# Optimization experiments

Measured on AMD Instinct MI355X. Metric: run time of the kernel, lower is better.

The kernel has to match this reference:

```python
import math
import jax, jax.numpy as jnp
from jax import lax
import numpy as np

D_MODEL = 1024
BATCH = 8
SEQ = 8192
DEPTH = 2

CTX_LEN = 256
GRID_W = 64
EPS = 1e-6
ROPE_BASE = 10000.0
Q_BLOCK = 128
f32 = jnp.float32

H_A = 4
DH_A = 64
DV_A = 2 * DH_A
A_W = H_A * DV_A
H_B = 4
DH_B = 128
B_W = H_B * DH_B
GDN_CHUNK = 64
CONV_K = 5
H_C = 8
DH_C = 128
WIN_R = 8
WIN_C = 16
MIX_ODD = H_C * DH_C

MIX_EVEN = A_W + B_W
EVEN_IN = 3 * A_W + 4 * B_W + 4 * H_B
EVEN_CUTS = [A_W, 2 * A_W, 3 * A_W, 3 * A_W + 3 * B_W, 3 * A_W + 4 * B_W]
FF_HIDDEN = ((8 * D_MODEL // 3 + 255) // 256) * 256
N_EVEN = (DEPTH + 1) // 2
N_ODD = DEPTH // 2


def rms_norm(x, gain):
    xf = x.astype(f32)
    y = xf * lax.rsqrt(jnp.mean(xf * xf, axis=-1, keepdims=True) + EPS)
    return (y * gain.astype(f32)).astype(x.dtype)


def l2_norm(x):
    return x * lax.rsqrt(jnp.sum(x * x, axis=-1, keepdims=True) + EPS)


def heads(t, n):
    b, l, _ = t.shape
    return t.reshape(b, l, n, -1).transpose(0, 2, 1, 3)


def merge_heads(t):
    b, h, l, d = t.shape
    return t.transpose(0, 2, 1, 3).reshape(b, l, h * d)


def axial_rope(l, dim):
    n_freq = dim // 4
    inv = ROPE_BASE ** (-jnp.arange(n_freq, dtype=f32) / n_freq)
    t = jnp.arange(l)
    row = (t // GRID_W).astype(f32)
    col = (t % GRID_W).astype(f32)
    ang = jnp.concatenate([row[:, None] * inv, col[:, None] * inv], axis=-1)
    return jnp.cos(ang), jnp.sin(ang)


def apply_rope(x, cos, sin):
    xf = x.astype(f32).reshape(*x.shape[:-1], x.shape[-1] // 2, 2)
    x0, x1 = xf[..., 0], xf[..., 1]
    out = jnp.stack([x0 * cos - x1 * sin, x0 * sin + x1 * cos], axis=-1)
    return out.reshape(x.shape).astype(x.dtype)


def softmax_attention(q, k, v):
    s = jnp.einsum('bhqd,bhkd->bhqk', q, k).astype(f32) * (q.shape[-1] ** -0.5)
    return jnp.einsum('bhqk,bhkd->bhqd', jax.nn.softmax(s, axis=-1).astype(v.dtype), v)


def over_query_blocks(fn, qs):
    b, h, l, _ = qs[0].shape
    nb = l // Q_BLOCK
    blocked = tuple(jnp.moveaxis(t.reshape(b, h, nb, Q_BLOCK, t.shape[-1]), 2, 0) for t in qs)
    out = lax.map(lambda qq: fn(*qq), blocked)
    return jnp.moveaxis(out, 0, 2).reshape(b, h, l, out.shape[-1])


def diff_core(q1, q2, k1, k2, v, lam):
    scale = DH_A ** -0.5
    p1 = jax.nn.softmax(jnp.einsum('bhqd,bhkd->bhqk', q1, k1).astype(f32) * scale, axis=-1)
    p2 = jax.nn.softmax(jnp.einsum('bhqd,bhkd->bhqk', q2, k2).astype(f32) * scale, axis=-1)
    return jnp.einsum('bhqk,bhkd->bhqd', (p1 - lam * p2).astype(v.dtype), v)


def diff_attention(q, k, v, qc, kc, vc, qk_gain, lam_vec, subln, lam_init, cos, sin, ctx_out):
    lv = lam_vec.astype(f32)
    lam = jnp.exp(jnp.sum(lv[0] * lv[1])) - jnp.exp(jnp.sum(lv[2] * lv[3])) + lam_init

    def split_maps(t, gain, rope):
        t = heads(t, H_A)
        b, h, l, _ = t.shape
        t = rms_norm(t.reshape(b, h, l, 2, DH_A), gain)
        t1, t2 = t[..., 0, :], t[..., 1, :]
        if rope:
            t1, t2 = apply_rope(t1, cos, sin), apply_rope(t2, cos, sin)
        return t1, t2

    q1, q2 = split_maps(q, qk_gain[0], True)
    k1, k2 = split_maps(k, qk_gain[1], True)
    k1c, k2c = split_maps(kc, qk_gain[1], False)
    vh, vch = heads(v, H_A), heads(vc, H_A)
    k1a = jnp.concatenate([k1c, k1], axis=2)
    k2a = jnp.concatenate([k2c, k2], axis=2)
    va = jnp.concatenate([vch, vh], axis=2)
    o = over_query_blocks(lambda a, b_: diff_core(a, b_, k1a, k2a, va, lam), (q1, q2))

    def post(t):
        return merge_heads(rms_norm(t, subln) * (1.0 - lam_init))

    oc = None
    if ctx_out:
        q1c, q2c = split_maps(qc, qk_gain[0], False)
        oc = post(diff_core(q1c, q2c, k1c, k2c, vch, lam))
    return post(o), oc


def short_conv(t, w):
    c = t.shape[-1]
    y = lax.conv_general_dilated(t, w[:, None, :].astype(t.dtype), window_strides=(1,),
                                 padding=[(CONV_K // 2, CONV_K // 2)],
                                 dimension_numbers=('NWC', 'WIO', 'NWC'), feature_group_count=c)
    return jax.nn.silu(y)


def gdn_inputs(qkv, gates, conv_w, a_log, dt_bias):
    y = short_conv(qkv, conv_w).astype(f32)
    q, k, v = jnp.split(y, 3, axis=-1)
    q = l2_norm(heads(q, H_B)) * (DH_B ** -0.5)
    k = l2_norm(heads(k, H_B))
    v = heads(v, H_B)
    b, l, _ = gates.shape
    g = gates.astype(f32).transpose(0, 2, 1)
    beta = jax.nn.sigmoid(g[:, :2 * H_B]).reshape(b, 2, H_B, l)
    a = g[:, 2 * H_B:].reshape(b, 2, H_B, l)
    log_alpha = -jnp.exp(a_log.astype(f32))[None, :, :, None] * jax.nn.softplus(a + dt_bias.astype(f32)[None, :, :, None])
    return q, k, v, log_alpha, beta


def gated_delta_chunked(q, k, v, log_a, beta, s0):
    b, h, l, dk = q.shape
    dv = v.shape[-1]
    n = l // GDN_CHUNK
    rs = lambda t: t.reshape(b, h, n, GDN_CHUNK, *t.shape[3:])
    q, k, v, log_a, beta = rs(q), rs(k), rs(v), rs(log_a), rs(beta)
    g = jnp.cumsum(log_a, axis=-1)
    idx = jnp.arange(GDN_CHUNK)
    causal = idx[:, None] >= idx[None, :]
    strict = idx[:, None] > idx[None, :]
    decay = jnp.exp(jnp.where(causal, g[..., :, None] - g[..., None, :], -jnp.inf))
    kk = jnp.einsum('bhncd,bhnsd->bhncs', k, k)
    lmat = jnp.where(strict, beta[..., :, None] * decay * kk, 0.0)
    rhs = jnp.concatenate([beta[..., None] * v, (beta * jnp.exp(g))[..., None] * k], axis=-1)
    sol = lax.linalg.triangular_solve(jnp.eye(GDN_CHUNK, dtype=f32) + lmat, rhs,
                                      left_side=True, lower=True, unit_diagonal=True)
    u0, w = sol[..., :dv], sol[..., dv:]
    aqk = jnp.einsum('bhncd,bhnsd->bhncs', q, k) * decay
    qg = q * jnp.exp(g)[..., None]
    kg = k * jnp.exp(g[..., -1:] - g)[..., None]
    gl = jnp.exp(g[..., -1])

    def step(s, inp):
        u0_c, w_c, aqk_c, qg_c, kg_c, gl_c = inp
        u = u0_c - w_c @ s
        o = qg_c @ s + aqk_c @ u
        s = gl_c[..., None, None] * s + jnp.swapaxes(kg_c, -1, -2) @ u
        return s, o

    xs = tuple(jnp.moveaxis(t, 2, 0) for t in (u0, w, aqk, qg, kg, gl))
    s_fin, o = lax.scan(step, s0, xs)
    return jnp.moveaxis(o, 0, 2).reshape(b, h, l, dv), s_fin


def bidirectional_delta(lat, ctx):
    q, k, v, la, be = lat
    qc, kc, vc, lac, bec = ctx
    s0 = jnp.zeros((q.shape[0], H_B, DH_B, DH_B), f32)
    fl = lambda t: jnp.flip(t, axis=2)
    oc_f, s_f = gated_delta_chunked(qc, kc, vc, lac[:, 0], bec[:, 0], s0)
    oc_b, s_b = gated_delta_chunked(fl(qc), fl(kc), fl(vc), fl(lac[:, 1]), fl(bec[:, 1]), s0)
    o_f, _ = gated_delta_chunked(q, k, v, la[:, 0], be[:, 0], s_f)
    o_b, _ = gated_delta_chunked(fl(q), fl(k), fl(v), fl(la[:, 1]), fl(be[:, 1]), s_b)
    return o_f + fl(o_b), oc_f + fl(oc_b)


def gated_deltanet(qkv, gate, gates, qkv_c, gate_c, gates_c, conv_w, a_log, dt_bias, gain, ctx_out):
    lat = gdn_inputs(qkv, gates, conv_w, a_log, dt_bias)
    ctxi = gdn_inputs(qkv_c, gates_c, conv_w, a_log, dt_bias)
    o_lat, o_ctx = bidirectional_delta(lat, ctxi)

    def post(o, gg):
        b, l, _ = gg.shape
        o = rms_norm(o.transpose(0, 2, 1, 3), gain) * jax.nn.silu(gg.astype(f32).reshape(b, l, H_B, DH_B))
        return o.reshape(b, l, B_W).astype(gg.dtype)

    return post(o_lat, gate), (post(o_ctx, gate_c) if ctx_out else None)


def even_mixer(h, hc, w_in, w_out, qk_gain, lam_vec, subln, lam_init, conv_w, a_log, dt_bias,
               gdn_gain, cos, sin, ctx_out):
    qa, ka, va, qkv_b, g_b, gates_b = jnp.split(h @ w_in, EVEN_CUTS, axis=-1)
    qac, kac, vac, qkv_bc, g_bc, gates_bc = jnp.split(hc @ w_in, EVEN_CUTS, axis=-1)
    a_lat, a_ctx = diff_attention(qa, ka, va, qac, kac, vac, qk_gain, lam_vec, subln, lam_init,
                                  cos, sin, ctx_out)
    b_lat, b_ctx = gated_deltanet(qkv_b, g_b, gates_b, qkv_bc, g_bc, gates_bc, conv_w, a_log,
                                  dt_bias, gdn_gain, ctx_out)
    out = jnp.concatenate([a_lat, b_lat], axis=-1) @ w_out
    out_c = jnp.concatenate([a_ctx, b_ctx], axis=-1) @ w_out if ctx_out else None
    return out, out_c


def neighbourhood_attention(q, k, v, k_ctx, v_ctx, rpb):
    b, h, l, d = q.shape
    rows = l // GRID_W
    wr = min(WIN_R, rows)
    scale = d ** -0.5
    grid = lambda t: t.reshape(b, h, rows, GRID_W, d)
    qg, kg, vg = grid(q), grid(k), grid(v)
    cols = np.arange(GRID_W)
    c_start = np.clip(cols - WIN_C // 2, 0, GRID_W - WIN_C)
    col_mask = (cols[None, :] >= c_start[:, None]) & (cols[None, :] < c_start[:, None] + WIN_C)
    dc_idx = np.clip(cols[None, :] - cols[:, None] + WIN_C - 1, 0, 2 * WIN_C - 2)
    rpb_c = rpb[:, :, dc_idx]

    def row_block(r):
        r_start = jnp.clip(r - wr // 2, 0, rows - wr)
        q_r = lax.dynamic_index_in_dim(qg, r, axis=2, keepdims=False)
        k_b = lax.dynamic_slice_in_dim(kg, r_start, wr, axis=2)
        v_b = lax.dynamic_slice_in_dim(vg, r_start, wr, axis=2)
        dr_idx = r_start + jnp.arange(wr) - r + WIN_R - 1
        bias = jnp.take(rpb_c, dr_idx, axis=1).transpose(0, 2, 1, 3)
        s_lat = jnp.einsum('bhqd,bhrkd->bhqrk', q_r, k_b).astype(f32) * scale + bias.astype(f32)
        s_lat = jnp.where(col_mask[:, None, :], s_lat, -jnp.inf).reshape(b, h, GRID_W, wr * GRID_W)
        s_ctx = jnp.einsum('bhqd,bhkd->bhqk', q_r, k_ctx).astype(f32) * scale
        p = jax.nn.softmax(jnp.concatenate([s_lat, s_ctx], axis=-1), axis=-1).astype(v.dtype)
        p_lat = p[..., :wr * GRID_W].reshape(b, h, GRID_W, wr, GRID_W)
        return (jnp.einsum('bhqrk,bhrkd->bhqd', p_lat, v_b)
                + jnp.einsum('bhqk,bhkd->bhqd', p[..., wr * GRID_W:], v_ctx))

    out = lax.map(row_block, jnp.arange(rows))
    return jnp.moveaxis(out, 0, 2).reshape(b, h, l, d)


def odd_mixer(h, hc, w_in, w_out, qk_gain, rpb, ctx_out):
    q, k, v = jnp.split(h @ w_in, 3, axis=-1)
    kc, vc = jnp.split(hc @ w_in[:, MIX_ODD:], 2, axis=-1)
    q, k, v = rms_norm(heads(q, H_C), qk_gain[0]), rms_norm(heads(k, H_C), qk_gain[1]), heads(v, H_C)
    kc, vc = rms_norm(heads(kc, H_C), qk_gain[1]), heads(vc, H_C)
    out = merge_heads(neighbourhood_attention(q, k, v, kc, vc, rpb)) @ w_out
    out_c = None
    if ctx_out:
# ... rest of the reference not shown
```

## Files before the change

kernel.hip:

```cpp
#include <hip/hip_runtime.h>
#include <hip/hip_cooperative_groups.h>
#include <cstdio>
#include <cstdint>
namespace cg = cooperative_groups;

#define LAS __attribute__((address_space(3)))
typedef unsigned short bf16_t;
typedef short bf16x8 __attribute__((ext_vector_type(8)));
typedef short s16x4 __attribute__((ext_vector_type(4)));
typedef float f32x4 __attribute__((ext_vector_type(4)));
typedef float f32x16 __attribute__((ext_vector_type(16)));
typedef unsigned u32x4 __attribute__((ext_vector_type(4)));
typedef unsigned u32x2 __attribute__((ext_vector_type(2)));

#ifndef N_LAUNCH_MODE
#define N_LAUNCH_MODE 1
#endif

constexpr int DM = 1024, NLAT = 65536, NCTX = 2048, MTOT = NLAT + NCTX, SEQ = 8192, CTXL = 256, FF = 2816;
constexpr int EV_N = 3600, EV_NP = 3840, OD_N = 3072;
constexpr int NCHUNKP = 64 * 132;
constexpr int NTHREADS = 512;
constexpr int LDS_BYTES = 135168;

constexpr size_t al256(size_t x) { return (x + 255) / 256 * 256; }
constexpr size_t WS_W_EVIN = 0;
constexpr size_t WS_W_EVOUT = WS_W_EVIN + al256((size_t)EV_NP * DM * 2);
constexpr size_t WS_W_ODIN = WS_W_EVOUT + al256((size_t)DM * DM * 2);
constexpr size_t WS_W_ODOUT = WS_W_ODIN + al256((size_t)OD_N * DM * 2);
constexpr size_t WS_W_FFIN = WS_W_ODOUT + al256((size_t)DM * DM * 2);
constexpr size_t WS_W_FFOUT = WS_W_FFIN + al256((size_t)2 * 2 * FF * DM * 2);
constexpr size_t WS_MOD = WS_W_FFOUT + al256((size_t)2 * DM * FF * 2);
constexpr size_t WS_H = WS_MOD + al256((size_t)2 * 9 * 6144 * 4);
constexpr size_t WS_PROJ = WS_H + al256((size_t)MTOT * DM * 2);
constexpr size_t WS_MIX = WS_PROJ + al256((size_t)MTOT * EV_NP * 2);
constexpr size_t WS_T = WS_MIX + al256((size_t)MTOT * DM * 2);
constexpr size_t WS_AQK = WS_T + al256((size_t)NCHUNKP * 4096 * 2);
constexpr size_t WS_GV = WS_AQK + al256((size_t)NCHUNKP * 4096 * 2);
constexpr size_t WS_BV = WS_GV + al256((size_t)NCHUNKP * 64 * 4);
constexpr size_t WS_GATES = WS_BV + al256((size_t)NCHUNKP * 64 * 4);
constexpr size_t WS_CTXRES = WS_GATES + al256((size_t)MTOT * 16 * 4);
constexpr size_t WS_END = WS_CTXRES + al256((size_t)NCTX * DM * 4);

struct Params {
    const float *x, *c, *ctx, *c_ctx, *ada_w, *ada_b, *norm_mix, *norm_ffn, *ffn_w_in, *ffn_w_out, *even_w_in, *even_w_out,
        *diff_qk_gain, *diff_lambda, *diff_subln, *gdn_conv, *gdn_a_log, *gdn_dt_bias, *gdn_norm, *odd_w_in, *odd_w_out, *na_qk_gain, *na_rpb;
    float* out; unsigned char* ws; int ph_lo, ph_hi;
};

__device__ __forceinline__ float bf2f(bf16_t b) { return __uint_as_float(((unsigned)b) << 16); }
__device__ __forceinline__ bf16_t f2bf(float f) { unsigned u = __float_as_uint(f); u += 0x7FFFu + ((u >> 16) & 1u); return (bf16_t)(u >> 16); }
__device__ __forceinline__ unsigned cvtpk(float lo, float hi) { unsigned r; asm volatile("v_cvt_pk_bf16_f32 %0, %1, %2" : "=v"(r) : "v"(lo), "v"(hi)); return r; }
__device__ __forceinline__ float siluf(float v) { return v / (1.f + __expf(-v)); }
__device__ __forceinline__ void unpack8(bf16x8 v, float* f) {
#pragma unroll
    for (int i = 0; i < 8; ++i) f[i] = bf2f((bf16_t)v[i]);
}
__device__ __forceinline__ bf16x8 pack8(const float* f) {
    u32x4 w = {cvtpk(f[0], f[1]), cvtpk(f[2], f[3]), cvtpk(f[4], f[5]), cvtpk(f[6], f[7])};
    return *reinterpret_cast<bf16x8*>(&w);
}

namespace pg8 {
constexpr int BM = 256, BK = 64, HALF = 128, HTB = HALF * BK * 2, STAGE_BYTES = 8 * HTB, NXCD = 8, WGM = 8;
__host__ __device__ __forceinline__ int lds_byte(int r, int c) { const int st = (r >> 4) * 2 + (c >> 5), rr = r & 15, cc = c & 31, ob = rr * 64 + cc * 2; return st * 1024 + (ob ^ (((ob >> 9) & 1) << 5)); }
// ... 178 lines not shown
template <int D0> __device__ __forceinline__ void pv_one(f32x16& od, int vb, bf16x8 pa0, bf16x8 pa1, bf16x8 pa2, bf16x8 pa3) {
    const s16x4 l0 = tr_read<v_rd_off(D0, 0, 0)>(vb), h0 = tr_read<v_rd_off(D0, 0, 1)>(vb), l1 = tr_read<v_rd_off(D0, 1, 0)>(vb), h1 = tr_read<v_rd_off(D0, 1, 1)>(vb);
    const s16x4 l2 = tr_read<v_rd_off(D0, 2, 0)>(vb), h2 = tr_read<v_rd_off(D0, 2, 1)>(vb), l3 = tr_read<v_rd_off(D0, 3, 0)>(vb), h3 = tr_read<v_rd_off(D0, 3, 1)>(vb);
    asm volatile("s_waitcnt lgkmcnt(0)" ::: "memory"); SBAR();
#define PK(L, H) (bf16x8){L[0], L[1], L[2], L[3], H[0], H[1], H[2], H[3]}
    od = __builtin_amdgcn_mfma_f32_32x32x16_bf16(pa0, PK(l0, h0), od, 0, 0, 0);
    od = __builtin_amdgcn_mfma_f32_32x32x16_bf16(pa1, PK(l1, h1), od, 0, 0, 0);
    od = __builtin_amdgcn_mfma_f32_32x32x16_bf16(pa2, PK(l2, h2), od, 0, 0, 0);
    od = __builtin_amdgcn_mfma_f32_32x32x16_bf16(pa3, PK(l3, h3), od, 0, 0, 0);
#undef PK
}
__device__ __forceinline__ void pv_d0(f32x16* o, int vb, bf16x8 pa0, bf16x8 pa1, bf16x8 pa2, bf16x8 pa3) {
    pv_one<0>(o[0], vb, pa0, pa1, pa2, pa3); pv_one<1>(o[1], vb, pa0, pa1, pa2, pa3); pv_one<2>(o[2], vb, pa0, pa1, pa2, pa3); pv_one<3>(o[3], vb, pa0, pa1, pa2, pa3);
}
#define PK4(P, BASE, OUT) do { unsigned a0 = cvtpk(P[BASE + 0], P[BASE + 1]), a1 = cvtpk(P[BASE + 2], P[BASE + 3]);   \
    unsigned b0 = cvtpk(P[BASE + 4], P[BASE + 5]), b1 = cvtpk(P[BASE + 6], P[BASE + 7]);                              \
    auto r0 = __builtin_amdgcn_permlane32_swap(a0, b0, false, false); auto r1 = __builtin_amdgcn_permlane32_swap(a1, b1, false, false); \
    u32x4 w = {r0[0], r1[0], r0[1], r1[1]}; OUT = *reinterpret_cast<bf16x8*>(&w); } while (0)
__device__ __forceinline__ float halfswap_add(float v) {
    auto rr = __builtin_amdgcn_permlane32_swap(__float_as_uint(v), __float_as_uint(v), false, false);
    return __uint_as_float(rr[0]) + __uint_as_float(rr[1]);
}

__device__ void ada_phase(const Params& p, unsigned char* lds) {
    float* sc = (float*)lds;
    float* red = (float*)(lds + 40960);
    float* mod = (float*)(p.ws + WS_MOD);
    const int tid = threadIdx.x;
    for (int j = blockIdx.x; j < 192; j += gridDim.x) {
        const int l = j / 96, n0 = (j % 96) * 64;
        for (int i = tid; i < 9 * 1024; i += NTHREADS) { const int r = i >> 10, k = i & 1023; const float v = r < 8 ? p.c[r * 1024 + k] : p.c_ctx[k]; sc[i] = v / (1.f + expf(-v)); }
        __syncthreads();
        const int col = tid & 63, ks = tid >> 6;
        float acc[9];
#pragma unroll
        for (int r = 0; r < 9; ++r) acc[r] = 0.f;
        const float* wp = p.ada_w + ((size_t)l * 1024 + ks * 128) * 6144 + n0 + col;
#pragma unroll 8
        for (int kk = 0; kk < 128; ++kk) { const float w = wp[(size_t)kk * 6144];
#pragma unroll
            for (int r = 0; r < 9; ++r) acc[r] += sc[r * 1024 + ks * 128 + kk] * w; }
#pragma unroll
        for (int r = 0; r < 9; ++r) red[(ks * 9 + r) * 64 + col] = acc[r];
        __syncthreads();
        for (int i = tid; i < 576; i += NTHREADS) { const int r = i >> 6, cc = i & 63; float s = p.ada_b[l * 6144 + n0 + cc];
            for (int k2 = 0; k2 < 8; ++k2) s += red[(k2 * 9 + r) * 64 + cc];
            mod[(size_t)(l * 9 + r) * 6144 + n0 + cc] = s; }
        __syncthreads();
    }
}
__device__ void wconv_phase(const Params& p, unsigned char* lds) {
    float* tl = (float*)lds;
    const int tid = threadIdx.x;
    const int T0 = 16 * 60, T1 = T0 + 16 * 16, T2 = T1 + 16 * 48, T3 = T2 + 16 * 16, T4 = T3 + 16 * 88, T5 = T4 + 16 * 88, T6 = T5 + 44 * 16, T7 = T6 + 44 * 16;
    for (int t = blockIdx.x; t < T7; t += gridDim.x) {
        const float* src; bf16_t* dst; int K, N, NP, mode = 0, tt;
        if (t < T0) { src = p.even_w_in; dst = (bf16_t*)(p.ws + WS_W_EVIN); K = 1024; N = EV_N; NP = EV_NP; tt = t; }
        else if (t < T1) { src = p.even_w_out; dst = (bf16_t*)(p.ws + WS_W_EVOUT); K = 1024; N = 1024; NP = 1024; tt = t - T0; }
        else if (t < T2) { src = p.odd_w_in; dst = (bf16_t*)(p.ws + WS_W_ODIN); K = 1024; N = OD_N; NP = OD_N; tt = t - T1; }
        else if (t < T3) { src = p.odd_w_out; dst = (bf16_t*)(p.ws + WS_W_ODOUT); K = 1024; N = 1024; NP = 1024; tt = t - T2; }
        else if (t < T4) { src = p.ffn_w_in; dst = (bf16_t*)(p.ws + WS_W_FFIN); K = 1024; N = 2 * FF; NP = 2 * FF; mode = 1; tt = t - T3; }
        else if (t < T5) { src = p.ffn_w_in + (size_t)1024 * 2 * FF; dst = (bf16_t*)(p.ws + WS_W_FFIN) + (size_t)2 * FF * 1024; K = 1024; N = 2 * FF; NP = 2 * FF; mode = 1; tt = t - T4; }
        else if (t < T6) { src = p.ffn_w_out; dst = (bf16_t*)(p.ws + WS_W_FFOUT); K = FF; N = 1024; NP = 1024; tt = t - T5; }
        else { src = p.ffn_w_out + (size_t)FF * 1024; dst = (bf16_t*)(p.ws + WS_W_FFOUT) + (size_t)1024 * FF; K = FF; N = 1024; NP = 1024; tt = t - T6; }
        const int nnt = NP / 64; const int k0 = (tt / nnt) * 64, n0 = (tt % nnt) * 64;
        int sn0;
        if (mode == 1) { const int tb = n0 >> 8, bj = (n0 >> 7) & 1, i0 = n0 & 127; sn0 = bj * FF + tb * 128 + i0; } else sn0 = n0;
        for (int e = tid; e < 4096; e += NTHREADS) { const int kk = e >> 6, nn = e & 63; const int sn = sn0 + nn;
            tl[kk * 65 + nn] = (sn < N) ? src[(size_t)(k0 + kk) * N + sn] : 0.f; }
        __syncthreads();
        for (int e = tid; e < 2048; e += NTHREADS) { const int nn = e >> 5, k2 = (e & 31) * 2;
            *(unsigned*)(dst + (size_t)(n0 + nn) * K + k0 + k2) = cvtpk(tl[k2 * 65 + nn], tl[(k2 + 1) * 65 + nn]); }
        __syncthreads();
    }
}

__device__ void norm_phase(const Params& p, const float* xlat, const float* xctx, int l, int which, int nrows) {
    const int lane = threadIdx.x & 63, wid = threadIdx.x >> 6;
    bf16_t* h = (bf16_t*)(p.ws + WS_H);
    const float* mod = (const float*)(p.ws + WS_MOD) + (size_t)l * 9 * 6144;
    const float* gain = (which ? p.norm_ffn : p.norm_mix) + l * 1024;
    const int shoff = which ? 3072 : 0, scoff = which ? 4096 : 1024;
    for (int row = blockIdx.x * 8 + wid; row < nrows; row += gridDim.x * 8) {
        const bool lat = row < NLAT;
        const float* src = lat ? xlat + (size_t)row * DM : xctx + (size_t)(row - NLAT) * DM;
        const float* mr = mod + (size_t)(lat ? (row >> 13) : 8) * 6144;
        f32x4 v[4]; float ss = 0.f;
#pragma unroll
        for (int i = 0; i < 4; ++i) { v[i] = *(const f32x4*)(src + lane * 4 + 256 * i); ss += v[i][0] * v[i][0] + v[i][1] * v[i][1] + v[i][2] * v[i][2] + v[i][3] * v[i][3]; }
#pragma unroll
        for (int o = 1; o < 64; o <<= 1) ss += __shfl_xor(ss, o);
        const float rstd = rsqrtf(ss * (1.f / 1024.f) + 1e-6f);
#pragma unroll
        for (int i = 0; i < 4; ++i) { const int c0 = lane * 4 + 256 * i;
            const f32x4 g = *(const f32x4*)(gain + c0), s1 = *(const f32x4*)(mr + scoff + c0), sh = *(const f32x4*)(mr + shoff + c0);
            float y[4];
#pragma unroll
            for (int j = 0; j < 4; ++j) y[j] = v[i][j] * rstd * g[j] * (1.f + s1[j]) + sh[j];
            u32x2 w; w.x = cvtpk(y[0], y[1]); w.y = cvtpk(y[2], y[3]);
            *(u32x2*)(h + (size_t)row * DM + c0) = w; }
    }
}

__device__ void prep0_phase(const Params& p) {
    const int lane = threadIdx.x & 63, wid = threadIdx.x >> 6;
    bf16_t* proj = (bf16_t*)(p.ws + WS_PROJ);
    bf16_t* qkvp = (bf16_t*)p.out;
    float* gbuf = (float*)(p.ws + WS_GATES);
    const int dsub = (lane & 7) * 8;
    const bool isrow = (lane & 7) < 4;
    float inv[4];
#pragma unroll
    for (int i = 0; i < 4; ++i) { const int pp = (lane & 7) * 4 + i; inv[i] = powf(10000.f, -(float)(pp & 15) / 16.f); }
    for (int row = blockIdx.x * 8 + wid; row < MTOT; row += gridDim.x * 8) {
        const bool lat = row < NLAT; const int t = lat ? (row & 8191) : ((row - NLAT) & 255); const int len = lat ? SEQ : CTXL;
        bf16_t* P = proj + (size_t)row * EV_NP;
        float cs[4], sn[4];
        if (lat) {
#pragma unroll
            for (int i = 0; i < 4; ++i) { const float ang = (isrow ? (float)(t >> 6) : (float)(t & 63)) * inv[i]; cs[i] = cosf(ang); sn[i] = sinf(ang); }
        } else {
#pragma unroll
            for (int i = 0; i < 4; ++i) { cs[i] = 1.f; sn[i] = 0.f; }
        }
#pragma unroll
        for (int which = 0; which < 2; ++which) {
            float v[8]; unpack8(*(const bf16x8*)(P + which * 512 + lane * 8), v);
// ... 26 lines not shown
                    for (int e = 0; e < 4; ++e) { y[e] += w0[e] * xv[e]; y[4 + e] += w1[e] * xv[4 + e]; } } }
#pragma unroll
            for (int e = 0; e < 8; ++e) y[e] = y[e] / (1.f + expf(-y[e]));
            if (i < 2) { float ss = 0.f;
#pragma unroll
                for (int e = 0; e < 8; ++e) ss += y[e] * y[e];
                ss += __shfl_xor(ss, 1); ss += __shfl_xor(ss, 2); ss += __shfl_xor(ss, 4); ss += __shfl_xor(ss, 8);
                const float s = rsqrtf(ss + 1e-6f) * (i == 0 ? 0.08838834764831845f : 1.f);
#pragma unroll
                for (int e = 0; e < 8; ++e) y[e] *= s; }
            *(bf16x8*)(qkvp + (size_t)row * 1536 + c0) = pack8(y);
        }
        if (lane < 16) { const float gv = bf2f(P[3584 + lane]); float o;
            if (lane < 8) o = 1.f / (1.f + expf(-gv));
            else { const float z = gv + p.gdn_dt_bias[lane - 8]; const float sp = z > 20.f ? z : log1pf(expf(z)); o = -expf(p.gdn_a_log[lane - 8]) * sp; }
            gbuf[(size_t)row * 16 + lane] = o; }
    }
}

__device__ __forceinline__ int gdn_row(int b, int pc, int tau, int dir) {
    const int tt = dir ? 63 - tau : tau;
    return pc < 4 ? NLAT + b * CTXL + pc * 64 + tt : b * SEQ + (pc - 4) * 64 + tt;
}
__device__ void gdn_pre_phase(const Params& p, unsigned char* lds) {
    const int lane = threadIdx.x & 63, wid = threadIdx.x >> 6;
    float* Lw = (float*)(lds + wid * 16896);
    float* gs = Lw + 4096; float* bs = gs + 64;
    const bf16_t* qkvp = (const bf16_t*)p.out;
    const float* gbuf = (const float*)(p.ws + WS_GATES);
    bf16_t* Tb = (bf16_t*)(p.ws + WS_T); bf16_t* Ab = (bf16_t*)(p.ws + WS_AQK);
    float* gv = (float*)(p.ws + WS_GV); float* bv = (float*)(p.ws + WS_BV);
    const int lane0 = lane;
    for (int cp = blockIdx.x * 8 + wid; cp < NCHUNKP; cp += gridDim.x * 8) {
        int lane = lane0; asm volatile("" : "+v"(lane));
        const int r32 = lane & 31, hi = lane >> 5;
        const int pc = cp % 132, ch = cp / 132, dir = ch & 1, h = (ch >> 1) & 3, b = ch >> 3;
        { const int R = gdn_row(b, pc, lane, dir);
          float g = gbuf[(size_t)R * 16 + 8 + dir * 4 + h]; const float be = gbuf[(size_t)R * 16 + dir * 4 + h];
#pragma unroll
          for (int o = 1; o < 64; o <<= 1) { const float t = __shfl_up(g, o); if (lane >= o) g += t; }
          gs[lane] = g; bs[lane] = be; gv[(size_t)cp * 64 + lane] = g; bv[(size_t)cp * 64 + lane] = be; }
        bf16x8 kf[2][8];
#pragma unroll
        for (int mi = 0; mi < 2; ++mi) { const size_t R = (size_t)gdn_row(b, pc, 32 * mi + r32, dir);
#pragma unroll
            for (int d0 = 0; d0 < 8; ++d0) kf[mi][d0] = *(const bf16x8*)(qkvp + R * 1536 + 512 + h * 128 + d0 * 16 + hi * 8); }
        bf16_t* Ao = Ab + (size_t)cp * 4096;
// ... 14 lines not shown
                for (int r = 0; r < 16; ++r) { const int tau = 32 * mi + crow(r, hi);
                    const float dec = tau >= sg ? expf(gs[tau] - gsg) : 0.f;
                    Lw[tau * 64 + sg] = tau > sg ? bs[tau] * dec * ckk[r] : 0.f;
                    Ao[tau * 64 + sg] = f2bf(cqk[r] * dec); }
                asm volatile("" ::: "memory");
            }
        }
#pragma unroll
        for (int r = 0; r < 16; ++r) Ao[crow(r, hi) * 64 + 32 + r32] = 0;
        float Tc[64];
#pragma unroll
        for (int i = 0; i < 64; ++i) { float a = (i == lane) ? 1.f : 0.f;
#pragma unroll
            for (int j = 0; j < i; ++j) a -= Lw[i * 64 + j] * Tc[j];
            Tc[i] = a; asm volatile("" ::: "memory"); }
        bf16_t* To = Tb + (size_t)cp * 4096;
#pragma unroll
        for (int i = 0; i < 64; ++i) To[i * 64 + lane] = f2bf(Tc[i]);
    }
}

constexpr int G_KA = 0, G_KV = 16384, G_QA = 32768, G_TT = 49152, G_AQ = G_TT + 9216, G_RT = G_AQ + 9216, G_UT = G_RT + 4608, G_UP = G_UT + 4608,
              G_ST = G_UP + 4608, G_ST2 = G_ST + 8704, G_VS = G_ST2 + 8704, G_GS = G_VS + 4096, G_BS = G_GS + 256, G_END = G_BS + 256;
__device__ void gdn_scan_phase(const Params& p, unsigned char* lds) {
    const int tid = threadIdx.x, lane = tid & 63, wid = tid >> 6, r32 = lane & 31, hi = lane >> 5;
    const bf16_t* qkvp = (const bf16_t*)p.out;
    const bf16_t* Tb = (const bf16_t*)(p.ws + WS_T); const bf16_t* Ab = (const bf16_t*)(p.ws + WS_AQK);
    const float* gv = (const float*)(p.ws + WS_GV); const float* bv = (const float*)(p.ws + WS_BV);
    bf16_t* obuf = (bf16_t*)(p.ws + WS_H);
    const float* gsl = (const float*)(lds + G_GS); const float* bsl = (const float*)(lds + G_BS);
    const int sr = tid >> 4, sc = (tid & 15) * 8;
    const int vb0 = (int)(uintptr_t)(lds + G_KV) + v_rd_base(lane);
    for (int wi = blockIdx.x; wi < 256; wi += gridDim.x) {
        const int chain = wi >> 2, cs = wi & 3, b = chain >> 3, h = (chain >> 1) & 3, dir = chain & 1;
        f32x16 Sacc = {};
        for (int i = tid; i < 2 * 8704 / 4; i += NTHREADS) ((unsigned*)(lds + G_ST))[i] = 0u;
        bf16x8 sk0, sk1, sq0, sq1, sT, sA, sV; float sg = 0.f;
#define GLOAD(step) do { const int pc_ = dir == 0 ? (step) : ((step) < 4 ? 3 - (step) : 4 + 127 - ((step) - 4)); \
        const size_t cp_ = (size_t)chain * 132 + pc_; \
        const size_t R0_ = (size_t)gdn_row(b, pc_, sr, dir), R1_ = (size_t)gdn_row(b, pc_, 32 + sr, dir); \
        sk0 = *(const bf16x8*)(qkvp + R0_ * 1536 + 512 + h * 128 + sc); sk1 = *(const bf16x8*)(qkvp + R1_ * 1536 + 512 + h * 128 + sc); \
        sq0 = *(const bf16x8*)(qkvp + R0_ * 1536 + h * 128 + sc); sq1 = *(const bf16x8*)(qkvp + R1_ * 1536 + h * 128 + sc); \
        sT = *(const bf16x8*)(Tb + cp_ * 4096 + tid * 8); sA = *(const bf16x8*)(Ab + cp_ * 4096 + tid * 8); \
        if (tid < 256) { const size_t Rv_ = (size_t)gdn_row(b, pc_, tid >> 2, dir); sV = *(const bf16x8*)(qkvp + Rv_ * 1536 + 1024 + h * 128 + cs * 32 + (tid & 3) * 8); } \
        if (tid < 64) sg = gv[cp_ * 64 + tid]; else if (tid < 128) sg = bv[cp_ * 64 + tid - 64]; } while (0)
#define GWRITE() do { *(bf16x8*)(lds + G_KA + KSWZ(sr, sc * 2)) = sk0; *(bf16x8*)(lds + G_KA + KSWZ(32 + sr, sc * 2)) = sk1; \
        *(bf16x8*)(lds + G_KV + v_st(sr, sc)) = sk0; *(bf16x8*)(lds + G_KV + v_st(32 + sr, sc)) = sk1; \
// ... 61 lines not shown
                for (int r = 0; r < 16; ++r) { const size_t R = (size_t)gdn_row(b, pc, 32 * mi + crow(r, hi), dir);
                    obuf[((size_t)dir * MTOT + R) * 512 + h * 128 + cs * 32 + r32] = f2bf(acc[r]); }
            } else if (wid >= 4) {
                const float gl = expf(gsl[63]);
#pragma unroll
                for (int r = 0; r < 16; ++r) Sacc[r] *= gl;
                const bf16x8 pa0 = *(const bf16x8*)(lds + G_UP + r32 * 144 + (0 + hi * 8) * 2), pa1 = *(const bf16x8*)(lds + G_UP + r32 * 144 + (16 + hi * 8) * 2),
                             pa2 = *(const bf16x8*)(lds + G_UP + r32 * 144 + (32 + hi * 8) * 2), pa3 = *(const bf16x8*)(lds + G_UP + r32 * 144 + (48 + hi * 8) * 2);
                const int d0 = wid - 4;
                if (d0 == 0) pv_one<0>(Sacc, vb0, pa0, pa1, pa2, pa3); else if (d0 == 1) pv_one<1>(Sacc, vb0, pa0, pa1, pa2, pa3);
                else if (d0 == 2) pv_one<2>(Sacc, vb0, pa0, pa1, pa2, pa3); else pv_one<3>(Sacc, vb0, pa0, pa1, pa2, pa3);
#pragma unroll
                for (int r = 0; r < 16; ++r) { const bf16_t sh = f2bf(Sacc[r]);
                    *(bf16_t*)(lds + G_ST + crow(r, hi) * 272 + (32 * d0 + r32) * 2) = sh;
                    *(bf16_t*)(lds + G_ST2 + crow(r, hi) * 272 + (32 * d0 + r32) * 2) = f2bf(Sacc[r] - bf2f(sh)); }
            }
            __syncthreads();
        }
#undef GLOAD
#undef GWRITE
    }
}

__device__ void gdn_post_phase(const Params& p) {
    const int lane = threadIdx.x & 63, wid = threadIdx.x >> 6;
    const bf16_t* obuf = (const bf16_t*)(p.ws + WS_H);
    const bf16_t* proj = (const bf16_t*)(p.ws + WS_PROJ);
    bf16_t* mix = (bf16_t*)(p.ws + WS_MIX);
    const int d = (lane & 15) * 8;
    for (int row = blockIdx.x * 8 + wid; row < MTOT; row += gridDim.x * 8) {
        float a[8], bb[8], g[8], y[8];
        unpack8(*(const bf16x8*)(obuf + (size_t)row * 512 + lane * 8), a);
        unpack8(*(const bf16x8*)(obuf + ((size_t)MTOT + row) * 512 + lane * 8), bb);
        unpack8(*(const bf16x8*)(proj + (size_t)row * EV_NP + 3072 + lane * 8), g);
        float ss = 0.f;
#pragma unroll
        for (int i = 0; i < 8; ++i) { a[i] += bb[i]; ss += a[i] * a[i]; }
        ss += __shfl_xor(ss, 1); ss += __shfl_xor(ss, 2); ss += __shfl_xor(ss, 4); ss += __shfl_xor(ss, 8);
        const float rstd = rsqrtf(ss * (1.f / 128.f) + 1e-6f);
#pragma unroll
        for (int i = 0; i < 8; ++i) y[i] = a[i] * rstd * p.gdn_norm[d + i] * (g[i] / (1.f + expf(-g[i])));
        *(bf16x8*)(mix + (size_t)row * DM + 512 + lane * 8) = pack8(y);
    }
}

__device__ void diffattn_phase(const Params& p, unsigned char* lds) {
    const int tid = threadIdx.x, wid = tid >> 6, lane = tid & 63, r32 = lane & 31, hi = lane >> 5;
    const bf16_t* proj = (const bf16_t*)(p.ws + WS_PROJ);
    bf16_t* mix = (bf16_t*)(p.ws + WS_MIX);
    float s01 = 0.f, s23 = 0.f;
    for (int i = 0; i < 64; ++i) { s01 += p.diff_lambda[i] * p.diff_lambda[64 + i]; s23 += p.diff_lambda[128 + i] * p.diff_lambda[192 + i]; }
    const float lam = expf(s01) - expf(s23) + 0.2f;
    float* X = (float*)lds; float* li = (float*)(lds + 131072) + wid * 64;
    const int sr = tid >> 4, sc = (tid & 15) * 8, vst0 = v_st(sr, sc), vst1 = v_st(32 + sr, sc);
    const int ksw0 = KSWZ(sr, sc * 2), ksw1 = KSWZ(32 + sr, sc * 2);
    const int vbase = (int)(uintptr_t)lds + v_rd_base(lane);
    const int map = wid >> 2, wq = wid & 3;
    unsigned char* Qs = lds + 98304 + wid * 4096 + lane * 16;
    for (int it = blockIdx.x; it < 2112; it += gridDim.x) {
        int b, h, NT, qrow0;
        if (it < 2048) { b = it >> 8; h = (it >> 6) & 3; const int qb = it & 63; NT = 132; qrow0 = b * SEQ + qb * 128; }
        else { const int j = it - 2048; b = j >> 3; h = (j >> 1) & 3; NT = 4; qrow0 = NLAT + b * CTXL + (j & 1) * 128; }
        { const bf16_t* qp = proj + (size_t)(qrow0 + 32 * wq + r32) * EV_NP + h * 128 + map * 64 + hi * 8;
#pragma unroll
          for (int d0 = 0; d0 < 4; ++d0) *(bf16x8*)(Qs + d0 * 1024) = *(const bf16x8*)(qp + d0 * 16); }
        f32x16 o[4] = {}; float lsum = 0.f;
        bf16x8 vs0, vs1, ks0, ks1;
#define DLOAD(j) do { const size_t R0_ = (size_t)((j) < 4 ? NLAT + b * CTXL + 64 * (j) : b * SEQ + 64 * ((j) - 4)) + sr; \
        const bf16_t* pp_ = proj + R0_ * EV_NP + h * 128 + sc; \
// ... 38 lines not shown
#pragma unroll
                for (int r = 0; r < 16; ++r) X[(wq * 64 + d0 * 16 + r) * 64 + lane] = o[d0][r] * rli[r] * lam;
        }
        __syncthreads();
        if (map == 0) {
#pragma unroll
            for (int d0 = 0; d0 < 4; ++d0)
#pragma unroll
                for (int r = 0; r < 16; ++r) o[d0][r] = o[d0][r] * rli[r] - X[(wq * 64 + d0 * 16 + r) * 64 + lane];
#pragma unroll
            for (int r = 0; r < 16; ++r) {
                float ss = o[0][r] * o[0][r] + o[1][r] * o[1][r] + o[2][r] * o[2][r] + o[3][r] * o[3][r];
                ss += __shfl_xor(ss, 1); ss += __shfl_xor(ss, 2); ss += __shfl_xor(ss, 4); ss += __shfl_xor(ss, 8); ss += __shfl_xor(ss, 16);
                const float rstd = rsqrtf(ss * (1.f / 128.f) + 1e-6f) * 0.8f;
                bf16_t* mp = mix + (size_t)(qrow0 + 32 * wq + crow(r, hi)) * DM + h * 128 + r32;
#pragma unroll
                for (int d0 = 0; d0 < 4; ++d0) mp[32 * d0] = f2bf(o[d0][r] * rstd * p.diff_subln[32 * d0 + r32]);
            }
        }
        __syncthreads();
    }
}

__device__ void natten_phase(const Params& p, unsigned char* lds) {
    const int tid = threadIdx.x, wid = tid >> 6, lane = tid & 63, r32 = lane & 31, hi = lane >> 5;
    const bf16_t* proj = (const bf16_t*)(p.ws + WS_PROJ);
    bf16_t* mix = (bf16_t*)(p.ws + WS_MIX);
    constexpr float L2E = 1.4426950408889634f;
    unsigned char* Vl = lds; unsigned char* Kl = lds + 32768;
    float* rpbs = (float*)(lds + 65536);
    float* li = (float*)(lds + 133120) + wid * 64;
    unsigned char* Qs = lds + 67584 + wid * 8192 + lane * 16;
    const int sr = tid >> 4, sc = (tid & 15) * 8, vst0 = v_st(sr, sc), vst1 = v_st(32 + sr, sc);
    const int vb0 = (int)(uintptr_t)Vl + v_rd_base(lane);
    const float* gkp = p.na_qk_gain + 128 + sc;
    for (int it = blockIdx.x; it < 2048; it += gridDim.x) {
        const int b = it >> 8, h = (it >> 5) & 7, rq = it & 31;
        const int grow = 4 * rq + (wid >> 1), qc = (wid & 1) * 32 + r32;
        const size_t qR = (size_t)b * SEQ + grow * 64 + qc;
        for (int i = tid; i < 465; i += NTHREADS) rpbs[i] = p.na_rpb[h * 465 + i] * L2E;
        { float ss = 0.f;
#pragma unroll
          for (int d0 = 0; d0 < 8; ++d0) { float qv[8]; unpack8(*(const bf16x8*)(proj + qR * OD_N + h * 128 + d0 * 16 + hi * 8), qv);
#pragma unroll
              for (int i = 0; i < 8; ++i) ss += qv[i] * qv[i]; }
          ss = halfswap_add(ss);
          const float rs = rsqrtf(ss * (1.f / 128.f) + 1e-6f) * 0.08838834764831845f * L2E;
// ... 48 lines not shown
                }
                bf16x8 pa0, pa1, pa2, pa3;
                PK4(p0, 0, pa0); PK4(p0, 8, pa1); PK4(p1, 0, pa2); PK4(p1, 8, pa3);
                pv_d0(o, vb0 + bf * 16384, pa0, pa1, pa2, pa3);
            }
            if (j + 1 < NT) NWRITE((j + 1) & 1);
            __syncthreads();
        }
#undef NLOAD
#undef KNORM
#undef NWRITE
        const float lt = halfswap_add(lsum);
        if (hi == 0) li[r32] = lt;
        asm volatile("s_waitcnt lgkmcnt(0)" ::: "memory");
#pragma unroll
        for (int r = 0; r < 16; ++r) { const float rl = 1.f / li[crow(r, hi)];
            bf16_t* mp = mix + ((size_t)b * SEQ + grow * 64 + (wid & 1) * 32 + crow(r, hi)) * DM + h * 128 + r32;
#pragma unroll
            for (int d0 = 0; d0 < 4; ++d0) mp[32 * d0] = f2bf(o[d0][r] * rl); }
        __syncthreads();
    }
}

constexpr int NPH = 18;
__global__ void __launch_bounds__(NTHREADS, 2) fwd_megakernel(Params p) {
    extern __shared__ __attribute__((aligned(16))) unsigned char lds[];
    cg::grid_group grid = cg::this_grid();
    LAS unsigned char* ldsl = (LAS unsigned char*)lds;
    const int lo = p.ph_lo, hi = p.ph_hi;
#ifdef ONLY_PH
#define IN(k) (((ONLY_PH >> (k)) & 1) && lo <= (k) && (k) < hi)
#else
#define IN(k) (lo <= (k) && (k) < hi)
#endif
#define SEAM(k) do { if (IN(k) && IN((k) + 1)) grid.sync(); } while (0)
    unsigned char* ws = p.ws;
    const bf16_t* H = (const bf16_t*)(ws + WS_H);
    bf16_t* PROJ = (bf16_t*)(ws + WS_PROJ);
    const bf16_t* MIX = (const bf16_t*)(ws + WS_MIX);
    float* CTXRES = (float*)(ws + WS_CTXRES);
    const float* MOD = (const float*)(ws + WS_MOD);
    const int G = gridDim.x, c = blockIdx.x;

    if (IN(0)) { ada_phase(p, lds); wconv_phase(p, lds); }
    SEAM(0);
    if (IN(1)) norm_phase(p, p.x, p.ctx, 0, 0, MTOT);
    SEAM(1);
    if (IN(2)) { pg8::Gemm g{H, (const bf16_t*)(ws + WS_W_EVIN), MTOT, EV_NP, DM}; pg8::StaticOrder S; S.init(MTOT, EV_NP, G, c);
        pg8::EpiBf16 E{PROJ, EV_NP}; pg8::gemm_phase(ldsl, g, S, E); }
    SEAM(2);
    if (IN(3)) prep0_phase(p);
    SEAM(3);
    if (IN(4)) gdn_pre_phase(p, lds);
    SEAM(4);
    if (IN(5)) { gdn_scan_phase(p, lds); __syncthreads(); diffattn_phase(p, lds); }
    SEAM(5);
    if (IN(6)) gdn_post_phase(p);
    SEAM(6);
    if (IN(7)) { pg8::Gemm g{MIX, (const bf16_t*)(ws + WS_W_EVOUT), MTOT, DM, DM}; pg8::StaticOrder S; S.init(MTOT, DM, G, c);
        pg8::EpiResid E{p.x, p.ctx, p.out, CTXRES, MOD, 2048}; pg8::gemm_phase(ldsl, g, S, E); }
    SEAM(7);
    if (IN(8)) norm_phase(p, p.out, CTXRES, 0, 1, MTOT);
    SEAM(8);
    if (IN(9)) { pg8::Gemm g{H, (const bf16_t*)(ws + WS_W_FFIN), MTOT, 2 * FF, DM}; pg8::StaticOrder S; S.init(MTOT, 2 * FF, G, c);
        pg8::EpiSwiglu E{PROJ, FF}; pg8::gemm_phase(ldsl, g, S, E); }
    SEAM(9);
    if (IN(10)) { pg8::Gemm g{PROJ, (const bf16_t*)(ws + WS_W_FFOUT), MTOT, DM, FF}; pg8::StaticOrder S; S.init(MTOT, DM, G, c);
        pg8::EpiResid E{p.out, CTXRES, p.out, CTXRES, MOD, 5120}; pg8::gemm_phase(ldsl, g, S, E); }
    SEAM(10);
    if (IN(11)) norm_phase(p, p.out, CTXRES, 1, 0, MTOT);
    SEAM(11);
    if (IN(12)) { pg8::Gemm g{H, (const bf16_t*)(ws + WS_W_ODIN), MTOT, OD_N, DM}; pg8::StaticOrder S; S.init(MTOT, OD_N, G, c);
        pg8::EpiBf16 E{PROJ, OD_N}; pg8::gemm_phase(ldsl, g, S, E); }
    SEAM(12);
    if (IN(13)) natten_phase(p, lds);
    SEAM(13);
    if (IN(14)) { pg8::Gemm g{MIX, (const bf16_t*)(ws + WS_W_ODOUT), NLAT, DM, DM}; pg8::StaticOrder S; S.init(NLAT, DM, G, c);
        pg8::EpiResid E{p.out, CTXRES, p.out, CTXRES, MOD + 9 * 6144, 2048}; pg8::gemm_phase(ldsl, g, S, E); }
    SEAM(14);
    if (IN(15)) norm_phase(p, p.out, CTXRES, 1, 1, NLAT);
    SEAM(15);
    if (IN(16)) { pg8::Gemm g{H, (const bf16_t*)(ws + WS_W_FFIN) + (size_t)2 * FF * DM, NLAT, 2 * FF, DM}; pg8::StaticOrder S; S.init(NLAT, 2 * FF, G, c);
        pg8::EpiSwiglu E{PROJ, FF}; pg8::gemm_phase(ldsl, g, S, E); }
    SEAM(16);
    if (IN(17)) { pg8::Gemm g{PROJ, (const bf16_t*)(ws + WS_W_FFOUT) + (size_t)DM * FF, NLAT, DM, FF}; pg8::StaticOrder S; S.init(NLAT, DM, G, c);
        pg8::EpiResid E{p.out, CTXRES, p.out, CTXRES, MOD + 9 * 6144, 5120}; pg8::gemm_phase(ldsl, g, S, E); }
#undef IN
#undef SEAM
}

extern "C" void kernel_launch(void* const* d_in, const int* in_sizes, int n_in, void* d_out, int out_size, void* d_ws, size_t ws_size, hipStream_t stream) {
    static int grid = 0;
    if (grid == 0) {
        if (n_in != 23 || ws_size < WS_END) { fprintf(stderr, "kernel_launch: n_in %d ws %zu (need %zu)\n", n_in, ws_size, (size_t)WS_END); grid = -1; return; }
        int dev = 0, cus = 0, per_cu = 0;
        hipGetDevice(&dev); hipDeviceGetAttribute(&cus, hipDeviceAttributeMultiprocessorCount, dev);
        if (hipFuncSetAttribute((const void*)fwd_megakernel, hipFuncAttributeMaxDynamicSharedMemorySize, LDS_BYTES) != hipSuccess) { fprintf(stderr, "hipFuncSetAttribute failed\n"); grid = -1; return; }
        if (hipOccupancyMaxActiveBlocksPerMultiprocessor(&per_cu, (const void*)fwd_megakernel, NTHREADS, LDS_BYTES) != hipSuccess || per_cu < 1) per_cu = 1;
        (void)hipGetLastError();
        grid = cus * 1;
    }
    if (grid < 0) return;
    Params p{};
    const float** pp = (const float**)&p;
    for (int i = 0; i < 23; ++i) pp[i] = (const float*)d_in[i];
    p.out = (float*)d_out; p.ws = (unsigned char*)d_ws;
#if N_LAUNCH_MODE == 1
    p.ph_lo = 0; p.ph_hi = NPH;
    void* args[] = {&p};
    hipError_t e = hipLaunchCooperativeKernel((void*)fwd_megakernel, dim3(grid), dim3(NTHREADS), args, LDS_BYTES, stream);
    if (e != hipSuccess) fprintf(stderr, "cooperative launch failed: %s (grid %d)\n", hipGetErrorString(e), grid);
#else
    for (int k = 0; k < NPH; ++k) { p.ph_lo = k; p.ph_hi = k + 1;
        hipLaunchKernelGGL(fwd_megakernel, dim3(grid), dim3(NTHREADS), LDS_BYTES, stream, p); }
#endif
}
```

Before: 8.285 ms.

## Replace cooperative grid.sync with a hierarchical per-XCD atomic barrier

```diff
diff --git a/kernel.hip b/kernel.hip
--- a/kernel.hip
+++ b/kernel.hip
@@ -21,7 +21,7 @@
 constexpr int EV_N = 3600, EV_NP = 3840, OD_N = 3072;
 constexpr int NCHUNKP = 64 * 132;
 constexpr int NTHREADS = 512;
-constexpr int LDS_BYTES = 135168;
+constexpr int LDS_BYTES = 135168 + 16;
 
 constexpr size_t al256(size_t x) { return (x + 255) / 256 * 256; }
 constexpr size_t WS_W_EVIN = 0;
@@ -40,7 +40,8 @@
 constexpr size_t WS_BV = WS_GV + al256((size_t)NCHUNKP * 64 * 4);
 constexpr size_t WS_GATES = WS_BV + al256((size_t)NCHUNKP * 64 * 4);
 constexpr size_t WS_CTXRES = WS_GATES + al256((size_t)MTOT * 16 * 4);
-constexpr size_t WS_END = WS_CTXRES + al256((size_t)NCTX * DM * 4);
+constexpr size_t WS_BAR = WS_CTXRES + al256((size_t)NCTX * DM * 4);
+constexpr size_t WS_END = WS_BAR + 16384;
 
 struct Params {
     const float *x, *c, *ctx, *c_ctx, *ada_w, *ada_b, *norm_mix, *norm_ffn, *ffn_w_in, *ffn_w_out, *even_w_in, *even_w_out,
@@ -265,7 +266,7 @@
     return __uint_as_float(rr[0]) + __uint_as_float(rr[1]);
 }
 
-__device__ void ada_phase(const Params& p, unsigned char* lds) {
+__device__ __forceinline__ void ada_phase(const Params& p, unsigned char* lds) {
     float* sc = (float*)lds;
     float* red = (float*)(lds + 40960);
     float* mod = (float*)(p.ws + WS_MOD);
@@ -292,7 +293,7 @@
         __syncthreads();
     }
 }
-__device__ void wconv_phase(const Params& p, unsigned char* lds) {
+__device__ __forceinline__ void wconv_phase(const Params& p, unsigned char* lds) {
     float* tl = (float*)lds;
     const int tid = threadIdx.x;
     const int T0 = 16 * 60, T1 = T0 + 16 * 16, T2 = T1 + 16 * 48, T3 = T2 + 16 * 16, T4 = T3 + 16 * 88, T5 = T4 + 16 * 88, T6 = T5 + 44 * 16, T7 = T6 + 44 * 16;
@@ -318,7 +319,7 @@
     }
 }
 
-__device__ void norm_phase(const Params& p, const float* xlat, const float* xctx, int l, int which, int nrows) {
+__device__ __forceinline__ void norm_phase(const Params& p, const float* xlat, const float* xctx, int l, int which, int nrows) {
     const int lane = threadIdx.x & 63, wid = threadIdx.x >> 6;
     bf16_t* h = (bf16_t*)(p.ws + WS_H);
     const float* mod = (const float*)(p.ws + WS_MOD) + (size_t)l * 9 * 6144;
@@ -345,7 +346,7 @@
     }
 }
 
-__device__ void prep0_phase(const Params& p) {
+__device__ __forceinline__ void prep0_phase(const Params& p) {
     const int lane = threadIdx.x & 63, wid = threadIdx.x >> 6;
     bf16_t* proj = (bf16_t*)(p.ws + WS_PROJ);
     bf16_t* qkvp = (bf16_t*)p.out;
@@ -418,7 +419,7 @@
     const int tt = dir ? 63 - tau : tau;
     return pc < 4 ? NLAT + b * CTXL + pc * 64 + tt : b * SEQ + (pc - 4) * 64 + tt;
 }
-__device__ void gdn_pre_phase(const Params& p, unsigned char* lds) {
+__device__ __forceinline__ void gdn_pre_phase(const Params& p, unsigned char* lds) {
     const int lane = threadIdx.x & 63, wid = threadIdx.x >> 6;
     float* Lw = (float*)(lds + wid * 16896);
     float* gs = Lw + 4096; float* bs = gs + 64;
@@ -479,7 +480,7 @@
 
 constexpr int G_KA = 0, G_KV = 16384, G_QA = 32768, G_TT = 49152, G_AQ = G_TT + 9216, G_RT = G_AQ + 9216, G_UT = G_RT + 4608, G_UP = G_UT + 4608,
               G_ST = G_UP + 4608, G_ST2 = G_ST + 8704, G_VS = G_ST2 + 8704, G_GS = G_VS + 4096, G_BS = G_GS + 256, G_END = G_BS + 256;
-__device__ void gdn_scan_phase(const Params& p, unsigned char* lds) {
+__device__ __forceinline__ void gdn_scan_phase(const Params& p, unsigned char* lds) {
     const int tid = threadIdx.x, lane = tid & 63, wid = tid >> 6, r32 = lane & 31, hi = lane >> 5;
     const bf16_t* qkvp = (const bf16_t*)p.out;
     const bf16_t* Tb = (const bf16_t*)(p.ws + WS_T); const bf16_t* Ab = (const bf16_t*)(p.ws + WS_AQK);
@@ -587,7 +588,7 @@
     }
 }
 
-__device__ void gdn_post_phase(const Params& p) {
+__device__ __forceinline__ void gdn_post_phase(const Params& p) {
     const int lane = threadIdx.x & 63, wid = threadIdx.x >> 6;
     const bf16_t* obuf = (const bf16_t*)(p.ws + WS_H);
     const bf16_t* proj = (const bf16_t*)(p.ws + WS_PROJ);
@@ -609,7 +610,7 @@
     }
 }
 
-__device__ void diffattn_phase(const Params& p, unsigned char* lds) {
+__device__ __forceinline__ void diffattn_phase(const Params& p, unsigned char* lds) {
     const int tid = threadIdx.x, wid = tid >> 6, lane = tid & 63, r32 = lane & 31, hi = lane >> 5;
     const bf16_t* proj = (const bf16_t*)(p.ws + WS_PROJ);
     bf16_t* mix = (bf16_t*)(p.ws + WS_MIX);
@@ -694,7 +695,7 @@
     }
 }
 
-__device__ void natten_phase(const Params& p, unsigned char* lds) {
+__device__ __forceinline__ void natten_phase(const Params& p, unsigned char* lds) {
     const int tid = threadIdx.x, wid = tid >> 6, lane = tid & 63, r32 = lane & 31, hi = lane >> 5;
     const bf16_t* proj = (const bf16_t*)(p.ws + WS_PROJ);
     bf16_t* mix = (bf16_t*)(p.ws + WS_MIX);
@@ -789,6 +790,71 @@
     }
 }
 
+#define XB_TMO      128
+#define XB_XCNT(j)  (256  + 64 * (j))
+#define XB_XSUB(j)  (1280 + 64 * (j))
+#define XB_XGEN(j)  (2304 + 64 * (j))
+#define XB_TOP      3328
+#define XB_TOPGEN   3392
+#define XCD_BAR_WORDS 3456
+#define XB_SPIN_CAP (1u << 22)
+__device__ __forceinline__ unsigned xb_ld(unsigned* p)              { return __hip_atomic_load(p, __ATOMIC_RELAXED, __HIP_MEMORY_SCOPE_AGENT); }
+__device__ __forceinline__ unsigned xb_add(unsigned* p, unsigned v) { return __hip_atomic_fetch_add(p, v, __ATOMIC_RELAXED, __HIP_MEMORY_SCOPE_AGENT); }
+__device__ __forceinline__ unsigned xb_xcc_id() { return (unsigned)__builtin_amdgcn_s_getreg((3 << 11) | 20) & 0xFu; }
+#define XB_SPIN(cond, bar) do { unsigned _sp = 0; while (cond) { __builtin_amdgcn_s_sleep(1); \
+    if ((++_sp & 255u) == 0u) { if (xb_ld(&(bar)[XB_TMO])) break; if (_sp > XB_SPIN_CAP) { atomicAdd(&(bar)[XB_TMO], 1u); break; } } } } while (0)
+struct XcdBarrier { unsigned* bar; unsigned x; volatile LAS unsigned* st; };
+__device__ __forceinline__ XcdBarrier xcd_barrier_post(unsigned* bar, volatile LAS unsigned* st) {
+    XcdBarrier b; b.bar = bar; b.x = xb_xcc_id(); b.st = st;
+    if (threadIdx.x == 0) (void)xb_add(&bar[XB_XCNT(b.x)], 1u);
+    return b;
+}
+__device__ __forceinline__ void xcd_barrier_complete(unsigned* bar, unsigned x, unsigned& nloc, unsigned& nx) {
+    const unsigned G = gridDim.x * gridDim.y * gridDim.z;
+    unsigned sum, cnt, mine, sp = 0u;
+    for (;;) {
+        sum = 0u; cnt = 0u; mine = 0u;
+#pragma unroll
+        for (unsigned j = 0; j < 16; ++j) { const unsigned c = xb_ld(&bar[XB_XCNT(j)]); sum += c; cnt += (c > 0u) ? 1u : 0u; mine = (j == x) ? c : mine; }
+        if (sum == G) break;
+        __builtin_amdgcn_s_sleep(1);
+        if ((++sp & 255u) == 0u) { if (xb_ld(&bar[XB_TMO])) break; if (sp > XB_SPIN_CAP) { atomicAdd(&bar[XB_TMO], 1u); break; } }
+    }
+    nloc = mine > 0u ? mine : 1u; nx = cnt > 0u ? cnt : 1u;
+}
+__device__ __forceinline__ void xcd_barrier(const XcdBarrier& b) {
+    asm volatile("s_waitcnt vmcnt(0)" ::: "memory");
+    __syncthreads();
+    if (threadIdx.x == 0) {
+        unsigned* bar = b.bar;
+        __builtin_amdgcn_s_waitcnt(0);
+        unsigned nloc = b.st[0], nx = b.st[1];
+        if (nloc == 0u) { xcd_barrier_complete(bar, b.x, nloc, nx); b.st[0] = nloc; b.st[1] = nx; }
+        const unsigned old = xb_add(&bar[XB_XSUB(b.x)], 1u);
+        const unsigned gen = old / nloc;
+        if (old + 1u == (gen + 1u) * nloc) {
+            __builtin_amdgcn_fence(__ATOMIC_RELEASE, "agent");
+            asm volatile("s_waitcnt vmcnt(0)" ::: "memory");
+            const unsigned og = xb_add(&bar[XB_TOP], 1u);
+            const unsigned tg = og / nx;
+            if (og + 1u == (tg + 1u) * nx) xb_add(&bar[XB_TOPGEN], 1u);
+            else XB_SPIN(xb_ld(&bar[XB_TOPGEN]) == tg, bar);
+            __builtin_amdgcn_fence(__ATOMIC_ACQUIRE, "agent");
+            xb_add(&bar[XB_XGEN(b.x)], 1u);
+            asm volatile("s_waitcnt vmcnt(0)" ::: "memory");
+        } else {
+            XB_SPIN(xb_ld(&bar[XB_XGEN(b.x)]) == gen, bar);
+            __builtin_amdgcn_fence(__ATOMIC_ACQUIRE, "agent");
+            asm volatile("s_waitcnt vmcnt(0)" ::: "memory");
+        }
+    }
+    __syncthreads();
+}
+
+#ifndef PROBE_REP
+#define PROBE_REP 0
+#endif
+#define REP(k) for (int rep_ = 0; rep_ < (((PROBE_REP >> (k)) & 1) ? 2 : 1); ++rep_)
 constexpr int NPH = 18;
 __global__ void __launch_bounds__(NTHREADS, 2) fwd_megakernel(Params p) {
     extern __shared__ __attribute__((aligned(16))) unsigned char lds[];
@@ -800,7 +866,7 @@
 #else
 #define IN(k) (lo <= (k) && (k) < hi)
 #endif
-#define SEAM(k) do { if (IN(k) && IN((k) + 1)) grid.sync(); } while (0)
+#define SEAM(k) do { if (IN(k) && IN((k) + 1)) { if ((k) == 0) grid.sync(); else { XcdBarrier xb_; xb_.bar = (unsigned*)(p.ws + WS_BAR); xb_.x = xb_xcc_id(); xb_.st = (volatile LAS unsigned*)(ldsl + 135168); xcd_barrier(xb_); } } } while (0)
     unsigned char* ws = p.ws;
     const bf16_t* H = (const bf16_t*)(ws + WS_H);
     bf16_t* PROJ = (bf16_t*)(ws + WS_PROJ);
@@ -808,28 +874,31 @@
     float* CTXRES = (float*)(ws + WS_CTXRES);
     const float* MOD = (const float*)(ws + WS_MOD);
     const int G = gridDim.x, c = blockIdx.x;
-
-    if (IN(0)) { ada_phase(p, lds); wconv_phase(p, lds); }
+    if (threadIdx.x < 4) ((volatile LAS unsigned*)(ldsl + 135168))[threadIdx.x] = 0u;
+    __syncthreads();
+    (void)xcd_barrier_post((unsigned*)(ws + WS_BAR), (volatile LAS unsigned*)(ldsl + 135168));
+
+    if (IN(0)) REP(0) { ada_phase(p, lds); wconv_phase(p, lds); }
     SEAM(0);
-    if (IN(1)) norm_phase(p, p.x, p.ctx, 0, 0, MTOT);
+    if (IN(1)) REP(1) norm_phase(p, p.x, p.ctx, 0, 0, MTOT);
     SEAM(1);
-    if (IN(2)) { pg8::Gemm g{H, (const bf16_t*)(ws + WS_W_EVIN), MTOT, EV_NP, DM}; pg8::StaticOrder S; S.init(MTOT, EV_NP, G, c);
+    if (IN(2)) REP(2) { pg8::Gemm g{H, (const bf16_t*)(ws + WS_W_EVIN), MTOT, EV_NP, DM}; pg8::StaticOrder S; S.init(MTOT, EV_NP, G, c);
         pg8::EpiBf16 E{PROJ, EV_NP}; pg8::gemm_phase(ldsl, g, S, E); }
     SEAM(2);
     if (IN(3)) prep0_phase(p);
     SEAM(3);
-    if (IN(4)) gdn_pre_phase(p, lds);
+    if (IN(4)) REP(4) gdn_pre_phase(p, lds);
     SEAM(4);
-    if (IN(5)) { gdn_scan_phase(p, lds); __syncthreads(); diffattn_phase(p, lds); }
+    if (IN(5)) { REP(20) { gdn_scan_phase(p, lds); __syncthreads(); } REP(5) { diffattn_phase(p, lds); __syncthreads(); } }
     SEAM(5);
-    if (IN(6)) gdn_post_phase(p);
+    if (IN(6)) REP(6) gdn_post_phase(p);
     SEAM(6);
-    if (IN(7)) { pg8::Gemm g{MIX, (const bf16_t*)(ws + WS_W_EVOUT), MTOT, DM, DM}; pg8::StaticOrder S; S.init(MTOT, DM, G, c);
+    if (IN(7)) REP(7) { pg8::Gemm g{MIX, (const bf16_t*)(ws + WS_W_EVOUT), MTOT, DM, DM}; pg8::StaticOrder S; S.init(MTOT, DM, G, c);
         pg8::EpiResid E{p.x, p.ctx, p.out, CTXRES, MOD, 2048}; pg8::gemm_phase(ldsl, g, S, E); }
     SEAM(7);
     if (IN(8)) norm_phase(p, p.out, CTXRES, 0, 1, MTOT);
     SEAM(8);
-    if (IN(9)) { pg8::Gemm g{H, (const bf16_t*)(ws + WS_W_FFIN), MTOT, 2 * FF, DM}; pg8::StaticOrder S; S.init(MTOT, 2 * FF, G, c);
+    if (IN(9)) REP(9) { pg8::Gemm g{H, (const bf16_t*)(ws + WS_W_FFIN), MTOT, 2 * FF, DM}; pg8::StaticOrder S; S.init(MTOT, 2 * FF, G, c);
         pg8::EpiSwiglu E{PROJ, FF}; pg8::gemm_phase(ldsl, g, S, E); }
     SEAM(9);
     if (IN(10)) { pg8::Gemm g{PROJ, (const bf16_t*)(ws + WS_W_FFOUT), MTOT, DM, FF}; pg8::StaticOrder S; S.init(MTOT, DM, G, c);
@@ -840,7 +909,7 @@
     if (IN(12)) { pg8::Gemm g{H, (const bf16_t*)(ws + WS_W_ODIN), MTOT, OD_N, DM}; pg8::StaticOrder S; S.init(MTOT, OD_N, G, c);
         pg8::EpiBf16 E{PROJ, OD_N}; pg8::gemm_phase(ldsl, g, S, E); }
     SEAM(12);
-    if (IN(13)) natten_phase(p, lds);
+    if (IN(13)) { natten_phase(p, lds); if ((PROBE_REP >> 13) & 1) { __syncthreads(); natten_phase(p, lds); } }
     SEAM(13);
     if (IN(14)) { pg8::Gemm g{MIX, (const bf16_t*)(ws + WS_W_ODOUT), NLAT, DM, DM}; pg8::StaticOrder S; S.init(NLAT, DM, G, c);
         pg8::EpiResid E{p.out, CTXRES, p.out, CTXRES, MOD + 9 * 6144, 2048}; pg8::gemm_phase(ldsl, g, S, E); }
@@ -868,6 +937,7 @@
         grid = cus * 1;
     }
     if (grid < 0) return;
+    if (hipMemsetAsync((char*)d_ws + WS_BAR, 0, 16384, stream) != hipSuccess) { fprintf(stderr, "memset failed\n"); return; }
     Params p{};
     const float** pp = (const float**)&p;
     for (int i = 0; i < 23; ++i) pp[i] = (const float*)d_in[i];
```

Measured after the change: 8.062 ms. 2.7% less time.
